# Kernel tuning notes

Hardware: AMD Instinct MI355X
Metric: run time of the kernel (lower is better)

## Reference

```python
"""Hybrid autoregressive decoder trunk, 4 layers.

Even layers: one combined q/k/v projection whose heads are split into two groups.
  - group A (8 heads): stick-breaking attention (no softmax, no positions, strictly causal).
  - group B (8 heads): causal dilated sliding-window attention (LongNet-style mixture of
    (window, dilation) = (128,1), (512,4), (2048,16)); partial rotary (first quarter of head
    dims, theta=500000); the three patterns are merged per position by their softmax
    denominators. Keys are gathered by stride (residue-class split) and attended in banded blocks.
  Head outputs are concatenated and sent through one output projection.
Odd layers: forgetting attention (FoX), 16 heads, data-dependent forget gates from the same
  combined projection; no other positional encoding.
Every layer: pre-RMSNorm mixer + residual, pre-RMSNorm SwiGLU FFN + residual. Final RMSNorm.

Input  x: (BATCH, SEQ, D_MODEL) float32.
Output  : (BATCH, SEQ, D_MODEL).
"""
import jax, jax.numpy as jnp
from jax import lax

D_MODEL = 1024
BATCH = 8
SEQ = 2048
DEPTH = 4

HEAD_DIM = 64
N_HEADS = D_MODEL // HEAD_DIM
N_SB_HEADS = N_HEADS // 2
N_FOX_HEADS = N_HEADS
D_ATTN = N_HEADS * HEAD_DIM
D_FF = -(-8 * D_MODEL // (3 * 256)) * 256
ROPE_THETA = 500000.0
ROT_DIM = HEAD_DIM // 4
Q_BLOCK = 128
DIL_PATTERNS = ((128, 1), (512, 4), (2048, 16))
RMS_EPS = 1e-5
N_EVEN = (DEPTH + 1) // 2
N_ODD = DEPTH // 2


def rms_norm(x, g):
    xf = x.astype(jnp.float32)
    y = xf * lax.rsqrt(jnp.mean(xf * xf, axis=-1, keepdims=True) + RMS_EPS)
    return (y * g.astype(jnp.float32)).astype(x.dtype)


def partial_rotary(x, pos):
    half = ROT_DIM // 2
    inv_freq = ROPE_THETA ** (-jnp.arange(half, dtype=jnp.float32) * 2.0 / ROT_DIM)
    ang = pos[:, None] * inv_freq[None, :]
    cos = jnp.cos(ang)[:, None, :].astype(x.dtype)
    sin = jnp.sin(ang)[:, None, :].astype(x.dtype)
    x1, x2, x_pass = x[..., :half], x[..., half:ROT_DIM], x[..., ROT_DIM:]
    return jnp.concatenate([x1 * cos - x2 * sin, x2 * cos + x1 * sin, x_pass], axis=-1)


def stick_breaking_attention(q, k, v):
    B, H, S, Dh = q.shape
    nb = S // Q_BLOCK
    qb = q.reshape(B, H, nb, Q_BLOCK, Dh).transpose(2, 0, 1, 3, 4)
    kpos = jnp.arange(S)

    def block(args):
        qblk, n = args
        z = jnp.einsum('bhqd,bhkd->bhqk', qblk, k).astype(jnp.float32)
        qpos = n * Q_BLOCK + jnp.arange(Q_BLOCK)
        strict = kpos[None, :] < qpos[:, None]
        log_1m_beta = jnp.where(strict, jax.nn.log_sigmoid(-z), 0.0)
        between = lax.cumsum(log_1m_beta, axis=3, reverse=True) - log_1m_beta
        a = jnp.where(strict, jnp.exp(jax.nn.log_sigmoid(z) + between), 0.0)
        return jnp.einsum('bhqk,bhkd->bhqd', a.astype(v.dtype), v)

    out = lax.map(block, (qb, jnp.arange(nb)))
    return out.transpose(1, 2, 0, 3, 4).reshape(B, H, S, Dh)


def dilated_window_attention(q, k, v, window, dilation):
    B, S, H, Dh = q.shape
    span = window // dilation
    L = S // dilation
    nb = -(-L // span)
    Lp = nb * span

    def to_blocks(t):
        t = t.reshape(B, L, dilation, H, Dh)
        t = jnp.pad(t, ((0, 0), (0, Lp - L), (0, 0), (0, 0), (0, 0)))
        return t.reshape(B, nb, span, dilation, H, Dh)

    def with_prev(t):
        prev = jnp.pad(t[:, :-1], ((0, 0), (1, 0), (0, 0), (0, 0), (0, 0), (0, 0)))
        return jnp.concatenate([prev, t], axis=2)

    qb = to_blocks(q)
    kw = with_prev(to_blocks(k))
    vw = with_prev(to_blocks(v))
    s = jnp.einsum('bnqrhd,bnkrhd->bnrhqk', qb, kw).astype(jnp.float32)
    a = jnp.arange(span)[None, :, None]
    kk = jnp.arange(2 * span)[None, None, :]
    blk = jnp.arange(nb)[:, None, None]
    valid = (kk >= a) & (kk <= a + span) & (blk * span - span + kk >= 0)
    s = jnp.where(valid[None, :, None, None], s, -jnp.inf)
    m = jnp.max(s, axis=-1, keepdims=True)
    p = jnp.exp(s - m)
    l = jnp.sum(p, axis=-1, keepdims=True)
    o = jnp.einsum('bnrhqk,bnkrhd->bnqrhd', (p / l).astype(v.dtype), vw)
    lse = (m + jnp.log(l))[..., 0]
    o = o.reshape(B, Lp, dilation, H, Dh)[:, :L].reshape(B, S, H, Dh)
    lse = lse.transpose(0, 1, 4, 2, 3).reshape(B, Lp, dilation, H)[:, :L].reshape(B, S, H)
    return o, lse


def forgetting_attention(q, k, v, log_f):
    B, H, S, Dh = q.shape
    F = lax.cumsum(log_f, axis=2)
    nb = S // Q_BLOCK
    qb = q.reshape(B, H, nb, Q_BLOCK, Dh).transpose(2, 0, 1, 3, 4)
    Fb = F.reshape(B, H, nb, Q_BLOCK).transpose(2, 0, 1, 3)
    kpos = jnp.arange(S)

    def block(args):
        qblk, Fq, n = args
        z = jnp.einsum('bhqd,bhkd->bhqk', qblk, k).astype(jnp.float32)
        z = z + Fq[..., None] - F[:, :, None, :]
        qpos = n * Q_BLOCK + jnp.arange(Q_BLOCK)
        z = jnp.where(kpos[None, :] <= qpos[:, None], z, -jnp.inf)
        p = jax.nn.softmax(z, axis=-1)
        return jnp.einsum('bhqk,bhkd->bhqd', p.astype(v.dtype), v)

    out = lax.map(block, (qb, Fb, jnp.arange(nb)))
    return out.transpose(1, 2, 0, 3, 4).reshape(B, H, S, Dh)


def even_mixer(h, w_qkv, w_o):
    B, S, _ = h.shape
    scale = HEAD_DIM ** -0.5
    qkv = (h @ w_qkv).reshape(B, S, 3, N_HEADS, HEAD_DIM)
    q, k, v = qkv[:, :, 0], qkv[:, :, 1], qkv[:, :, 2]
    qa = (q[:, :, :N_SB_HEADS] * scale).transpose(0, 2, 1, 3)
    ka = k[:, :, :N_SB_HEADS].transpose(0, 2, 1, 3)
    va = v[:, :, :N_SB_HEADS].transpose(0, 2, 1, 3)
    out_a = stick_breaking_attention(qa, ka, va).transpose(0, 2, 1, 3)
    pos = jnp.arange(S, dtype=jnp.float32)
    qd = partial_rotary(q[:, :, N_SB_HEADS:], pos) * scale
    kd = partial_rotary(k[:, :, N_SB_HEADS:], pos)
    vd = v[:, :, N_SB_HEADS:]
    outs, lses = [], []
    for window, dilation in DIL_PATTERNS:
        o_p, lse_p = dilated_window_attention(qd, kd, vd, window, dilation)
        outs.append(o_p)
        lses.append(lse_p)
    mix = jax.nn.softmax(jnp.stack(lses), axis=0)
    out_b = jnp.einsum('pbsh,pbshd->bshd', mix.astype(vd.dtype), jnp.stack(outs))
    o = jnp.concatenate([out_a, out_b], axis=2).reshape(B, S, D_ATTN)
    return o @ w_o


def odd_mixer(h, w_qkvf, b_forget, w_o):
    B, S, _ = h.shape
    scale = HEAD_DIM ** -0.5
    proj = h @ w_qkvf
    qkv = proj[..., :3 * D_ATTN].reshape(B, S, 3, N_FOX_HEADS, HEAD_DIM)
    f_logit = proj[..., 3 * D_ATTN:] + b_forget
    log_f = jax.nn.log_sigmoid(f_logit.astype(jnp.float32)).transpose(0, 2, 1)
    q = (qkv[:, :, 0] * scale).transpose(0, 2, 1, 3)
    k = qkv[:, :, 1].transpose(0, 2, 1, 3)
    v = qkv[:, :, 2].transpose(0, 2, 1, 3)
    o = forgetting_attention(q, k, v, log_f).transpose(0, 2, 1, 3).reshape(B, S, D_ATTN)
    return o @ w_o


def swiglu(h, w_in, w_out):
    g, u = jnp.split(h @ w_in, 2, axis=-1)
    return (jax.nn.silu(g) * u) @ w_out


def setup_inputs(seed: int = 0) -> dict:
    key = jax.random.key(seed)
    ks = jax.random.split(key, 12)
    f32 = jnp.float32
    res_scale = (2.0 * DEPTH) ** -0.5
    x = jax.random.normal(ks[0], (BATCH, SEQ, D_MODEL), f32)
    norm_mix = 1.0 + 0.02 * jax.random.normal(ks[1], (DEPTH, D_MODEL), f32)
    w_qkv_even = jax.random.normal(ks[2], (N_EVEN, D_MODEL, 3 * D_ATTN), f32) * D_MODEL ** -0.5
    w_o_even = jax.random.normal(ks[3], (N_EVEN, D_ATTN, D_MODEL), f32) * (D_ATTN ** -0.5 * res_scale)
    w_qkvf_odd = jax.random.normal(ks[4], (N_ODD, D_MODEL, 3 * D_ATTN + N_FOX_HEADS), f32) * D_MODEL ** -0.5
    b_forget = jax.random.uniform(ks[5], (N_ODD, N_FOX_HEADS), f32, minval=1.0, maxval=4.0)
    w_o_odd = jax.random.normal(ks[6], (N_ODD, D_ATTN, D_MODEL), f32) * (D_ATTN ** -0.5 * res_scale)
    norm_ffn = 1.0 + 0.02 * jax.random.normal(ks[7], (DEPTH, D_MODEL), f32)
    w_ffn_in = jax.random.normal(ks[8], (DEPTH, D_MODEL, 2 * D_FF), f32) * D_MODEL ** -0.5
    w_ffn_out = jax.random.normal(ks[9], (DEPTH, D_FF, D_MODEL), f32) * (D_FF ** -0.5 * res_scale)
    norm_final = 1.0 + 0.02 * jax.random.normal(ks[10], (D_MODEL,), f32)
    return {"x": x, "norm_mix": norm_mix, "w_qkv_even": w_qkv_even, "w_o_even": w_o_even,
            "w_qkvf_odd": w_qkvf_odd, "b_forget": b_forget, "w_o_odd": w_o_odd,
            "norm_ffn": norm_ffn, "w_ffn_in": w_ffn_in, "w_ffn_out": w_ffn_out,
            "norm_final": norm_final}


def reference(x, norm_mix, w_qkv_even, w_o_even, w_qkvf_odd, b_forget, w_o_odd,
              norm_ffn, w_ffn_in, w_ffn_out, norm_final):
    for layer in range(DEPTH):
        h = rms_norm(x, norm_mix[layer])
        if layer % 2 == 0:
            x = x + even_mixer(h, w_qkv_even[layer // 2], w_o_even[layer // 2])
        else:
            x = x + odd_mixer(h, w_qkvf_odd[layer // 2], b_forget[layer // 2], w_o_odd[layer // 2])
        h = rms_norm(x, norm_ffn[layer])
        x = x + swiglu(h, w_ffn_in[layer], w_ffn_out[layer])
    return rms_norm(x, norm_final)
```

## Files before the change

kernel.hip:

```cpp
#include <hip/hip_runtime.h>
#include <hip/hip_cooperative_groups.h>
#include <cstdio>
#include <cstdint>
namespace cg = cooperative_groups;
namespace pg8 {
#define PG8_LAS __attribute__((address_space(3)))
typedef unsigned short bf16_t;
typedef short bf16x8 __attribute__((ext_vector_type(8)));
typedef float f32x4 __attribute__((ext_vector_type(4)));
typedef unsigned u32x4 __attribute__((ext_vector_type(4)));
constexpr int BM = 256, BK = 64, HALF = 128, HTB = HALF * BK * 2  , STAGE_BYTES = 8 * HTB, NXCD = 8, WGM = 8;

__host__ __device__ __forceinline__ int lds_byte(int r, int c) { const int st = (r >> 4) * 2 + (c >> 5), rr = r & 15, cc = c & 31, ob = rr * 64 + cc * 2; return st * 1024 + (ob ^ (((ob >> 9) & 1) << 5)); }
__host__ __device__ __forceinline__ void stage_rc(int b, int& R, int& C) { const int st = b / 1024, sb = b % 1024, swz = sb ^ (((sb >> 9) & 1) << 5); R = (st >> 1) * 16 + swz / 64; C = (st & 1) * 32 + (swz % 64) / 2; }
__host__ __device__ __forceinline__ int perm32(int rho) { const int n = rho >> 4, i = rho & 15; return 8 * (i >> 2) + 4 * n + (i & 3); }

struct Unit { int pm, pn; };
struct Gemm { const bf16_t* A; const bf16_t* Bt; int M, N, K; };

struct StaticOrder {
    int nM, nN, nwg, G, c;
    __host__ __device__ void init(int M, int N, int G_, int c_) { nM = M / BM; nN = N / BM; nwg = nM * nN; G = G_; c = c_; }
    __host__ __device__ bool next(int i, Unit& u) const {
        const long L = (long)i * G + c; if (L >= nwg) return false;
// ... 167 lines not shown
            PG8_LDB(B0, 1, 0); PG8_LDB(B1, 1, 1); PG8_SCHED; PG8_LDA(At, 1, 0); PG8_STAGE(PG8_SA(0, 1), a2 + hstep, voffA);
            PG8_WAIT_V(8); PG8_WAIT_L(0); PG8_BAR; PG8_MMA(0, 0, At, B0); PG8_MMA(0, 1, At, B1); PG8_BAR; PG8_SCHED;
            PG8_LDA(At, 1, 1); PG8_STAGE(PG8_SB(1, 0), b3, voffB); PG8_STAGE(PG8_SB(1, 1), b3 + hstep, voffB); PG8_STAGE(PG8_SA(1, 0), a3, voffA);
            PG8_WAIT_V(8); PG8_WAIT_L(0); PG8_BAR; PG8_MMA(1, 0, At, B0); PG8_MMA(1, 1, At, B1); PG8_BAR; PG8_SCHED;
            } else {
            PG8_LDB(B0, 0, 0); PG8_SCHED; PG8_LDA(At, 0, 0); PG8_STAGE(PG8_SA(1, 1), a1 + hstep, voffA);
            PG8_WAIT_L(8); PG8_BAR; PG8_WAIT_L(0); PG8_MMA(0, 0, At, B0); PG8_BAR; PG8_SCHED;
            PG8_LDB(B1, 0, 1); PG8_STAGE(PG8_SB(0, 0), b2, voffB);
            PG8_BAR; PG8_WAIT_L(0); PG8_MMA(0, 1, At, B1); PG8_BAR;
            PG8_LDA(At, 0, 1); PG8_STAGE(PG8_SA(0, 0), a2, voffA);
            PG8_BAR; PG8_WAIT_L(0); PG8_MMA(1, 0, At, B0); PG8_BAR; PG8_SCHED;
            PG8_STAGE(PG8_SB(0, 1), b2 + hstep, voffB);
            PG8_WAIT_V(6); PG8_BAR; PG8_MMA(1, 1, At, B1); PG8_BAR;
            PG8_LDB(B0, 1, 0); PG8_SCHED; PG8_LDA(At, 1, 0); PG8_STAGE(PG8_SA(0, 1), a2 + hstep, voffA);
            PG8_WAIT_L(8); PG8_BAR; PG8_WAIT_L(0); PG8_MMA(0, 0, At, B0); PG8_BAR; PG8_SCHED;
            PG8_LDB(B1, 1, 1); PG8_STAGE(PG8_SB(1, 0), b3, voffB);
            PG8_BAR; PG8_WAIT_L(0); PG8_MMA(0, 1, At, B1); PG8_BAR;
            PG8_LDA(At, 1, 1); PG8_STAGE(PG8_SA(1, 0), a3, voffA);
            PG8_BAR; PG8_WAIT_L(0); PG8_MMA(1, 0, At, B0); PG8_BAR; PG8_SCHED;
            PG8_STAGE(PG8_SB(1, 1), b3 + hstep, voffB);
            PG8_WAIT_V(6); PG8_BAR; PG8_MMA(1, 1, At, B1); PG8_BAR;
            }
        }
        if constexpr (ALIGN_EPI) { if (wr == 0) PG8_BAR; }
        if constexpr (!Epi::AFTER_DRAIN) { E(acc, cur, wr, wc, fr, fq); S.done(cur); }
        if (!has_next) break;
#pragma unroll
        for (int a = 0; a < 2; ++a)
#pragma unroll
            for (int b = 0; b < 2; ++b)
#pragma unroll
                for (int m = 0; m < 4; ++m)
#pragma unroll
                    for (int n = 0; n < 2; ++n) acc[a][b][m][n] = (f32x4){0.f, 0.f, 0.f, 0.f};
        cur = nxt; cA = nA; cB = nB; ++ui;
        if constexpr (ALIGN_EPI) { if (wr == 1) PG8_BAR; }
    }
    PG8_WAIT_V(0);
    if constexpr (!ALIGN_EPI) { if (wr == 0) PG8_BAR; }
    PG8_BAR;
    if constexpr (Epi::AFTER_DRAIN) { E.fused(acc, cur, wr, wc, fr, fq, lds, wid, lane); S.done(cur); }
#undef PG8_SA
#undef PG8_SB
#undef PG8_STAGE
#undef PG8_LDA
#undef PG8_LDB
#undef PG8_MMA
#undef PG8_WAIT_V
#undef PG8_WAIT_L
#undef PG8_BAR
#undef PG8_SCHED
}
}

#define LAS __attribute__((address_space(3)))
typedef unsigned short bf16_t;
typedef short bf16x8 __attribute__((ext_vector_type(8)));
typedef short s16x4 __attribute__((ext_vector_type(4)));
typedef float f32x4 __attribute__((ext_vector_type(4)));
typedef float f32x16 __attribute__((ext_vector_type(16)));
typedef unsigned u32x4 __attribute__((ext_vector_type(4)));
typedef unsigned u32x2 __attribute__((ext_vector_type(2)));

constexpr int NB = 8, SEQ = 2048, DM = 1024, MTOK = NB * SEQ, DFF = 2816, NLAYER = 4, QKV_LD = 3072;
constexpr int NWAVES = 8, NTHR = 512;
constexpr float LOG2E = 1.4426950408889634f;
constexpr int LDS_BYTES = 147456;
constexpr int VROW = 192;
constexpr int VTILE = 32 * VROW;
constexpr int LDS_F = 49152;
constexpr int NPHASE = 2 + 5 * NLAYER;
constexpr int LDS_MISC = 131072;

constexpr size_t MiB = 1u << 20;
constexpr size_t SZ_WQKV = (size_t)3072 * 1024 * 2, SZ_WO = (size_t)1024 * 1024 * 2, SZ_WI = (size_t)5632 * 1024 * 2, SZ_WOUT = (size_t)1024 * 2816 * 2;
constexpr size_t SZ_WLAYER = SZ_WQKV + SZ_WO + SZ_WI + SZ_WOUT;
constexpr size_t WS_W = 0;
constexpr size_t WS_XB = 104 * MiB;
constexpr size_t WS_XRES = WS_XB + 32 * MiB;
constexpr size_t WS_QKV = WS_XRES + 64 * MiB;
constexpr size_t WS_ATT = WS_QKV + 96 * MiB;
constexpr size_t WS_SMALL = WS_ATT + 32 * MiB;
constexpr size_t WS_ROWSS = WS_SMALL;
constexpr size_t WS_ROT = WS_ROWSS + (size_t)9 * MTOK * 4;
constexpr size_t WS_WF = WS_ROT + (size_t)2048 * 16 * 4;
constexpr size_t WS_LOCF = WS_WF + (size_t)2 * 16 * 1024 * 4;
constexpr size_t WS_TOTF = WS_LOCF + (size_t)128 * 2048 * 4;
constexpr size_t WS_LSE = WS_TOTF + (size_t)128 * 32 * 4;
constexpr size_t WS_BAR = WS_LSE + (size_t)2 * MTOK * 8 * 4;
constexpr size_t WS_END = WS_BAR + 16384;
static_assert(SZ_WLAYER * 4 <= 104 * MiB, "weights fit");

struct Args {
    const float* x; const float* norm_mix; const float* w_qkv_even; const float* w_o_even; const float* w_qkvf_odd; const float* b_forget; const float* w_o_odd;
    const float* norm_ffn; const float* w_ffn_in; const float* w_ffn_out; const float* norm_final;
    float* out; unsigned char* ws; int ph_lo, ph_hi;
};

__device__ __forceinline__ unsigned f2bf(float f) { unsigned u = __builtin_bit_cast(unsigned, f); return (u + 0x7fffu + ((u >> 16) & 1u)) >> 16; }
__device__ __forceinline__ unsigned pk2(float lo, float hi) { return f2bf(lo) | (f2bf(hi) << 16); }
__device__ __forceinline__ unsigned cvtpk(float lo, float hi) { unsigned r; asm volatile("v_cvt_pk_bf16_f32 %0, %1, %2" : "=v"(r) : "v"(lo), "v"(hi)); return r; }
__device__ __forceinline__ float wave_sum(float v) {
#pragma unroll
    for (int o = 1; o < 64; o <<= 1) v += __shfl_xor(v, o);
    return v;
}
// ... 199 lines not shown
                for (int r = 0; r < 16; ++r) { const int ki = key0 + 16 * (r >> 3) + (r & 7); if (ki >= qi) { L[r] = 0.f; s[r] = -1e30f; } }
            }
            float sA = ((L[0] + L[1]) + (L[2] + L[3])) + ((L[4] + L[5]) + (L[6] + L[7]));
            float sB = ((L[8] + L[9]) + (L[10] + L[11])) + ((L[12] + L[13]) + (L[14] + L[15]));
            const float pA = __shfl_xor(sA, 32), pB = __shfl_xor(sB, 32);
            const float offA = sB + pB + (hh == 0 ? pA : 0.f), offB = (hh == 0 ? pB : 0.f);
            float run = R + offA;
#pragma unroll
            for (int e = 7; e >= 0; --e) { const float lr = L[e]; s[e] = __builtin_amdgcn_exp2f(s[e] + run); run += lr; }
            run = R + offB;
#pragma unroll
            for (int e = 15; e >= 8; --e) { const float lr = L[e]; s[e] = __builtin_amdgcn_exp2f(s[e] + run); run += lr; }
            R += (sA + sB) + (pA + pB);
        }
        { u32x4 w0, w1;
          w0.x = cvtpk(s[0], s[1]); w0.y = cvtpk(s[2], s[3]); w0.z = cvtpk(s[4], s[5]); w0.w = cvtpk(s[6], s[7]);
          w1.x = cvtpk(s[8], s[9]); w1.y = cvtpk(s[10], s[11]); w1.z = cvtpk(s[12], s[13]); w1.w = cvtpk(s[14], s[15]);
          pb[0] = __builtin_bit_cast(bf16x8, w0); pb[1] = __builtin_bit_cast(bf16x8, w1); }
        asm volatile("" ::: "memory");
#pragma unroll
        for (int db = 0; db < 2; ++db)
#pragma unroll
            for (int kk = 0; kk < 2; ++kk) {
                const s16x4 lo4 = vtr(vr + (16 * kk) * VROW + 64 * db), hi4 = vtr(vr + (16 * kk + 4) * VROW + 64 * db);
                const bf16x8 av = {lo4[0], lo4[1], lo4[2], lo4[3], hi4[0], hi4[1], hi4[2], hi4[3]};
                O[db] = __builtin_amdgcn_mfma_f32_32x32x16_bf16(av, pb[kk], O[db], 0, 0, 0);
            }
        asm volatile("s_waitcnt lgkmcnt(0)" ::: "memory");
        } else { asm volatile("s_waitcnt lgkmcnt(0)" ::: "memory"); O[0][0] += __builtin_bit_cast(float, (int)kc[0][0]) ; }
        if (MODE == 2) { if (__builtin_amdgcn_ballot_w64(R >= -160.f) == 0ull) break; }
        kb = kbn;
    }
#undef AT_ISSUE
    asm volatile("s_waitcnt vmcnt(0)" ::: "memory");
    if (MODE != 2) {
        l += __shfl_xor(l, 32);
        const float inv = 1.0f / l;
#pragma unroll
        for (int r = 0; r < 16; ++r) { O[0][r] *= inv; O[1][r] *= inv; }
        lse2 = m + __builtin_amdgcn_logf(l);
    }
}

__device__ __forceinline__ void store_o_bf16(const f32x16 (&O)[2], bf16_t* att_row  , int hh) {
#pragma unroll
    for (int db = 0; db < 2; ++db)
#pragma unroll
        for (int i = 0; i < 4; ++i) {
            u32x2 w; w.x = cvtpk(O[db][4 * i], O[db][4 * i + 1]); w.y = cvtpk(O[db][4 * i + 2], O[db][4 * i + 3]);
            *(u32x2*)(att_row + 32 * db + 8 * i + 4 * hh) = w;
        }
}

template <int DBG>
__device__ __forceinline__ void fox_phase(const Args& a, LAS unsigned char* lds, int vwg, int G) {
    const int tid = otid(), lane = tid & 63, wave = __builtin_amdgcn_readfirstlane(tid >> 6), n = lane & 31, hh = lane >> 5;
    const bf16_t* qkv = (const bf16_t*)(a.ws + WS_QKV); bf16_t* att = (bf16_t*)(a.ws + WS_ATT);
    const float* locF = (const float*)(a.ws + WS_LOCF); const float* totF = (const float*)(a.ws + WS_TOTF);
    LAS float* Fs = (LAS float*)(lds + LDS_F); LAS float* pre = Fs + 2048;
    LAS unsigned char* vlds = lds + wave * VTILE;
    for (int j = vwg; j < 256; j += G) {
        const int bh = j >> 1, b = bh >> 4, h = bh & 15;
        __syncthreads();
        if (tid < 32) { float p = 0.f; for (int s = 0; s < tid; ++s) p += totF[bh * 32 + s]; pre[tid] = p; }
        __syncthreads();
        for (int t = tid; t < 2048; t += NTHR) Fs[t] = locF[(size_t)bh * 2048 + t] + pre[t >> 6];
        __syncthreads();
        const bf16_t* base = qkv + (size_t)(b * SEQ) * QKV_LD + h * 64;
        for (int ui = 0; ui < 4; ++ui) {
            const int u = (j & 1) ? ((ui < 2) ? 2 + ui : 7 - ui) : ((ui < 2) ? ui : 9 - ui);
            const int qt = 8 * u + wave;
            f32x16 O[2]; float lse;
            attn_task<0, DBG>(base, base + 1024, base + 2048, (size_t)QKV_LD, 32 * qt, 0, qt, vlds, Fs, O, lse);
            store_o_bf16(O, att + (size_t)(b * SEQ + 32 * qt + n) * DM + h * 64, hh);
        }
    }
}

template <int PART>
__device__ __forceinline__ void even_attn_phase(const Args& a, LAS unsigned char* lds, int vwg, int G) {
    const int tid = otid(), lane = tid & 63, wave = __builtin_amdgcn_readfirstlane(tid >> 6), n = lane & 31, hh = lane >> 5;
    const bf16_t* qkv = (const bf16_t*)(a.ws + WS_QKV); bf16_t* att = (bf16_t*)(a.ws + WS_ATT);
    float* part = a.out;
    float* plse = (float*)(a.ws + WS_LSE);
    LAS unsigned char* vlds = lds + wave * VTILE;
    const LAS float* nof = (const LAS float*)lds;
    for (int j = vwg; j < 256; j += G) {
        const int bh = j >> 2, b = bh >> 3, hl = bh & 7, c = j & 3;
        if (PART & 1) { const bf16_t* base = qkv + (size_t)(b * SEQ) * QKV_LD + hl * 64;
          for (int ui = 0; ui < 2; ++ui) {
              const int u = ui ? 7 - c : c, qt = 8 * u + wave;
              f32x16 O[2]; float lse;
              attn_task<2>(base, base + 1024, base + 2048, (size_t)QKV_LD, 32 * qt, 0, qt, vlds, nof, O, lse);
              store_o_bf16(O, att + (size_t)(b * SEQ + 32 * qt + n) * DM + hl * 64, hh);
          } }
        if (!(PART & 2)) continue;
        const bf16_t* base = qkv + (size_t)(b * SEQ) * QKV_LD + (8 + hl) * 64;
        for (int p = 0; p < 2; ++p) {
            const int dil = p ? 4 : 1;
            for (int ti = 0; ti < 2; ++ti) {
                const int task = wave + 8 * ti;
                const int res = p ? (task & 3) : 0, tile = p ? (task >> 2) : task;
                const int q0 = (p ? 128 * c : 512 * c) + 32 * tile;
                const int kbh = q0 >> 5, kbl = kbh - 4 < 0 ? 0 : kbh - 4;
                const bf16_t* bp = base + (size_t)res * QKV_LD;
                f32x16 O[2]; float lse;
                attn_task<1>(bp, bp + 1024, bp + 2048, (size_t)dil * QKV_LD, q0, kbl, kbh, vlds, nof, O, lse);
                const int tok = res + dil * (q0 + n);
                float* pr = part + ((size_t)p * MTOK + (size_t)(b * SEQ + tok)) * 512 + hl * 64;
#pragma unroll
                for (int db = 0; db < 2; ++db)
#pragma unroll
                    for (int i = 0; i < 4; ++i) *(f32x4*)(pr + 32 * db + 8 * i + 4 * hh) = (f32x4){O[db][4 * i], O[db][4 * i + 1], O[db][4 * i + 2], O[db][4 * i + 3]};
                if (hh == 0) plse[((size_t)p * MTOK + (size_t)(b * SEQ + tok)) * 8 + hl] = lse;
            }
        }
        __syncthreads();
        for (int ti = 0; ti < 2; ++ti) {
            const int res = wave + 8 * ti, q0 = 32 * c;
            const bf16_t* bp = base + (size_t)res * QKV_LD;
            f32x16 O[2]; float lse3;
            attn_task<1>(bp, bp + 1024, bp + 2048, (size_t)16 * QKV_LD, q0, 0, c, vlds, nof, O, lse3);
            const int tok = res + 16 * (q0 + n); const size_t grow = (size_t)(b * SEQ + tok);
            const float l1 = plse[grow * 8 + hl], l2 = plse[((size_t)MTOK + grow) * 8 + hl];
            const float mx = fmaxf(lse3, fmaxf(l1, l2));
            float w1 = __builtin_amdgcn_exp2f(l1 - mx), w2 = __builtin_amdgcn_exp2f(l2 - mx), w3 = __builtin_amdgcn_exp2f(lse3 - mx);
            const float inv = 1.0f / (w1 + w2 + w3); w1 *= inv; w2 *= inv; w3 *= inv;
// ... 101 lines not shown
#ifndef DBG_FOX
#define DBG_FOX 0
#endif
#ifndef REP_QKV
#define REP_QKV 1
#endif
#ifndef REP_FG
#define REP_FG 1
#endif
#ifndef REP_FFI
#define REP_FFI 1
#endif
#ifndef REP_PRO
#define REP_PRO 1
#endif
#ifndef REP_SYNC
#define REP_SYNC 1
#endif
#ifndef REP_FOX
#define REP_FOX 1
#endif
#ifndef REP_EVEN
#define REP_EVEN 1
#endif
__global__ void __launch_bounds__(NTHR, 2) fwd_kernel(Args a) {
    extern __shared__ __attribute__((aligned(16))) unsigned char lds_raw[];
    LAS unsigned char* lds = (LAS unsigned char*)lds_raw;
    cg::grid_group grid = cg::this_grid();
    const int G = gridDim.x, vwg = blockIdx.x;
    unsigned char* ws = a.ws;
    bf16_t* xb = (bf16_t*)(ws + WS_XB); float* xres = (float*)(ws + WS_XRES); bf16_t* qkv = (bf16_t*)(ws + WS_QKV); bf16_t* hid = (bf16_t*)(ws + WS_QKV);
    bf16_t* att = (bf16_t*)(ws + WS_ATT); float* rowss = (float*)(ws + WS_ROWSS); const float* rot = (const float*)(ws + WS_ROT);
    unsigned* barw = (unsigned*)(ws + WS_BAR);
    volatile LAS unsigned* bst = (volatile LAS unsigned*)(lds + LDS_MISC);
    if (threadIdx.x == 0) { bst[0] = 0u; bst[1] = 0u; }
    if (blockIdx.x == 0) { for (int i = threadIdx.x; i < XCD_BAR_WORDS; i += NTHR) barw[i] = 0u; }
    __syncthreads();
    XcdBarrier bar; bar.bar = barw; bar.x = 0; bar.st = bst;
    bool posted = false;
    for (int ph = a.ph_lo; ph < a.ph_hi; ++ph) {
        if (ph == 0) { for (int rep = 0; rep < REP_PRO; ++rep) { prologue(a, lds, vwg, G); __syncthreads(); } }
        else if (ph == NPHASE - 1) final_phase(a, vwg, G);
        else {
            const int l = (ph - 1) / 5, sp = (ph - 1) % 5;
            const bf16_t* wl = (const bf16_t*)(ws + WS_W + (size_t)l * SZ_WLAYER);
            const bf16_t* w_qkv = wl; const bf16_t* w_o = (const bf16_t*)((const unsigned char*)wl + SZ_WQKV);
            const bf16_t* w_in = (const bf16_t*)((const unsigned char*)wl + SZ_WQKV + SZ_WO); const bf16_t* w_out = (const bf16_t*)((const unsigned char*)wl + SZ_WQKV + SZ_WO + SZ_WI);
            if (sp == 0) {
                pg8::Gemm g{xb, w_qkv, MTOK, 3072, 1024}; pg8::StaticOrder S; S.init(MTOK, 3072, G, vwg);
                pg8::EpiQKV E{qkv, rowss + (size_t)(2 * l) * MTOK, rot, (l & 1) ? 0 : 1};
                for (int rep = 0; rep < REP_QKV; ++rep) { pg8::gemm_phase<pg8::EpiQKV, pg8::StaticOrder, true, true>(lds, g, S, E); __syncthreads(); }
                if (l & 1) { for (int rep = 0; rep < REP_FG; ++rep) { __syncthreads(); fgate_phase(a, l >> 1, lds, vwg, G); } }
            } else if (sp == 1) {
                if (l & 1) { if (DBG_FOX) { fox_phase<DBG_FOX>(a, lds, vwg, G); __syncthreads(); } fox_phase<0>(a, lds, vwg, G); } else { if (DBG_EVEN) { even_attn_phase<DBG_EVEN>(a, lds, vwg, G); __syncthreads(); } even_attn_phase<3>(a, lds, vwg, G); }
            } else if (sp == 2) {
                pg8::Gemm g{att, w_o, MTOK, 1024, 1024}; pg8::StaticOrder S; S.init(MTOK, 1024, G, vwg);
                pg8::EpiResid E{l == 0 ? a.x : xres, xres, xb, rowss + (size_t)(2 * l + 1) * MTOK};
                pg8::gemm_phase<pg8::EpiResid, pg8::StaticOrder, true, true>(lds, g, S, E);
            } else if (sp == 3) {
                pg8::Gemm g{xb, w_in, MTOK, 5632, 1024}; pg8::StaticOrder S; S.init(MTOK, 5632, G, vwg);
                pg8::EpiSwiGLU E{hid, rowss + (size_t)(2 * l + 1) * MTOK};
                for (int rep = 0; rep < REP_FFI; ++rep) { pg8::gemm_phase<pg8::EpiSwiGLU, pg8::StaticOrder, true, true>(lds, g, S, E); __syncthreads(); }
            } else {
                pg8::Gemm g{hid, w_out, MTOK, 1024, 2816}; pg8::StaticOrder S; S.init(MTOK, 1024, G, vwg);
                pg8::EpiResid E{xres, xres, xb, rowss + (size_t)(2 * l + 2) * MTOK};
                pg8::gemm_phase<pg8::EpiResid, pg8::StaticOrder, true, true>(lds, g, S, E);
            }
        }
        if (ph + 1 < a.ph_hi) {
            if (!posted) { grid.sync(); bar = xcd_barrier_post(barw, bst); posted = true; }
            else { for (int rep = 0; rep < REP_SYNC; ++rep) xcd_barrier(bar); }
        }
    }
}

#ifndef N_LAUNCH_MODE
#define N_LAUNCH_MODE 1
#endif

extern "C" void kernel_launch(void* const* d_in, const int* in_sizes, int n_in, void* d_out, int out_size, void* d_ws, size_t ws_size, hipStream_t stream) {
    static int grid = 0;
    if (grid == 0) {
        if (n_in != 11 || out_size != MTOK * DM || ws_size < WS_END) { fprintf(stderr, "kernel_launch: unexpected sizes n_in %d out %d ws %zu (need %zu)\n", n_in, out_size, ws_size, (size_t)WS_END); grid = -1; return; }
        int dev = 0, cus = 0, per_cu = 0;
        hipGetDevice(&dev); hipDeviceGetAttribute(&cus, hipDeviceAttributeMultiprocessorCount, dev);
        if (hipFuncSetAttribute((const void*)fwd_kernel, hipFuncAttributeMaxDynamicSharedMemorySize, LDS_BYTES) != hipSuccess) { fprintf(stderr, "kernel_launch: hipFuncSetAttribute failed\n"); grid = -1; return; }
        if (hipOccupancyMaxActiveBlocksPerMultiprocessor(&per_cu, (const void*)fwd_kernel, NTHR, LDS_BYTES) != hipSuccess || per_cu < 1) { fprintf(stderr, "kernel_launch: occupancy query says %d\n", per_cu); per_cu = 1; }
        (void)hipGetLastError();
        grid = cus * 1;
        fprintf(stderr, "kernel_launch: grid %d (cus %d, per_cu %d)\n", grid, cus, per_cu);
    }
    if (grid < 0) return;
    Args a{};
    a.x = (const float*)d_in[0]; a.norm_mix = (const float*)d_in[1]; a.w_qkv_even = (const float*)d_in[2]; a.w_o_even = (const float*)d_in[3];
    a.w_qkvf_odd = (const float*)d_in[4]; a.b_forget = (const float*)d_in[5]; a.w_o_odd = (const float*)d_in[6]; a.norm_ffn = (const float*)d_in[7];
    a.w_ffn_in = (const float*)d_in[8]; a.w_ffn_out = (const float*)d_in[9]; a.norm_final = (const float*)d_in[10];
    a.out = (float*)d_out; a.ws = (unsigned char*)d_ws;
#if N_LAUNCH_MODE == 1
    a.ph_lo = 0; a.ph_hi = NPHASE;
    void* args[] = {&a};
    hipError_t e = hipLaunchCooperativeKernel((const void*)fwd_kernel, dim3(grid), dim3(NTHR), args, LDS_BYTES, stream);
    if (e != hipSuccess) fprintf(stderr, "cooperative launch failed: %s (grid %d)\n", hipGetErrorString(e), grid);
#else
    for (int ph = 0; ph < NPHASE; ++ph) {
        a.ph_lo = ph; a.ph_hi = ph + 1;
        hipLaunchKernelGGL(fwd_kernel, dim3(grid), dim3(NTHR), LDS_BYTES, stream, a);
    }
// ... 3 lines not shown
```

Measured before the change: 2.699 ms.

## Replace FoX attention with workgroup-cooperative, software-pipelined attention unit

The per-wave FoX attention task is replaced by a new attention body in which the whole workgroup shares K/V tiles. Those tiles are loaded into a triple-buffered LDS ring via direct global-to-LDS DMA, and QK^T MFMAs are interleaved with the exp/pack work and PV MFMAs of the previous tile. Softmax rescaling is lazy: the output is rescaled only when the row max exceeds a threshold. This aims to cut redundant per-wave K/V loads and hide memory and exp latency behind matrix work. In exchange it adds heavy hand scheduling and inline asm, plus threshold-based rescaling that could affect numerics.

```diff
diff --git a/kernel.hip b/kernel.hip
--- a/kernel.hip
+++ b/kernel.hip
@@ -243,6 +243,232 @@
 #undef PG8_SCHED
 }
 }
+#include <hip/hip_bf16.h>
+#include <cmath>
+namespace attn_body {
+using bf16=__hip_bfloat16;
+using bf16x8=__attribute__((ext_vector_type(8)))short;
+using s16x4=__attribute__((ext_vector_type(4)))short;
+using f32x16=__attribute__((ext_vector_type(16)))float;
+using u32x4=__attribute__((ext_vector_type(4)))unsigned;
+using f32x4_t=__attribute__((ext_vector_type(4)))float;
+constexpr int BATCH=8,NHEAD=16,SEQ=2048,D=64,DM=3072,DMO=1024;
+constexpr int NW=8,QBLK=32,QB=QBLK*NW,KVBLK=64,NQB=SEQ/QB;
+constexpr int ATTN_PITCH=DM, ATTN_UNIT_ROWS=QB;
+__device__ __forceinline__ int crow(int r,int hi){return (r&3)+8*(r>>2)+4*hi;}
+#define SBAR() __builtin_amdgcn_sched_barrier(0)
+__device__ __forceinline__ void cmask(f32x16&p0,f32x16&p1,int jb,int qrel,int hi){
+  const float NEG=-INFINITY; int kb=64*jb+4*hi;
+  #pragma unroll
+  for(int r=0;r<16;++r){int kv=kb+(r&3)+8*(r>>2); if(kv>qrel)p0[r]=NEG; if(kv+32>qrel)p1[r]=NEG;}
+}
+
+constexpr int NSLOT=3, SLOTB=8192;
+constexpr int LDS_K=0, LDS_V=NSLOT*SLOTB, LDS_WS=2*NSLOT*SLOTB, LDS_OST=LDS_WS+NW*64*4, LDS_BYTES=LDS_OST+NW*4096;
+constexpr float C2=0.125f*1.4426950408889634f;
+__device__ __forceinline__ void glds16(const void*gsrc,unsigned lds_dst){unsigned keep;
+  asm volatile("s_mov_b32 %0, m0\n\ts_mov_b32 m0, %2\n\ts_nop 0\n\tglobal_load_lds_dwordx4 %1, off\n\ts_mov_b32 m0, %0":"=&s"(keep):"v"(gsrc),"s"(lds_dst):"memory");}
+__device__ __forceinline__ float max3f(float a,float b,float c){float r;asm("v_max3_f32 %0, %1, %2, %3":"=v"(r):"v"(a),"v"(b),"v"(c));return r;}
+__device__ __forceinline__ float max2f(float a,float b){float r;asm("v_max_f32_e32 %0, %1, %2":"=v"(r):"v"(a),"v"(b));return r;}
+__device__ __forceinline__ float fadd_s(float a,float b){float r;asm("v_add_f32_e32 %0, %1, %2":"=v"(r):"v"(a),"v"(b));return r;}
+__device__ __forceinline__ float fsub_s(float a,float b){float r;asm("v_sub_f32_e32 %0, %1, %2":"=v"(r):"v"(a),"v"(b));return r;}
+typedef float f32x2_t __attribute__((ext_vector_type(2))); typedef __bf16 bf16x2_t __attribute__((ext_vector_type(2)));
+__device__ __forceinline__ unsigned cvtpk_s(float lo,float hi){f32x2_t v={lo,hi};bf16x2_t b=__builtin_convertvector(v,bf16x2_t);return __builtin_bit_cast(unsigned,b);}
+#define WAIT_BAR(N) asm volatile("s_waitcnt vmcnt(" #N ") lgkmcnt(0)\n\ts_barrier":::"memory")
+
+__device__ __forceinline__ void qkt(f32x16&p0,f32x16&p1,const char*Kslot,const bf16x8*qr,int r32,int hi){
+  const char*kb=Kslot+hi*1024+r32*16;
+  #pragma unroll
+  for(int d0=0;d0<4;++d0){
+    const bf16x8 b0=*reinterpret_cast<const bf16x8*>(kb+d0*2048);
+    const bf16x8 b1=*reinterpret_cast<const bf16x8*>(kb+d0*2048+512);
+    p0=__builtin_amdgcn_mfma_f32_32x32x16_bf16(b0,qr[d0],p0,0,0,0);p1=__builtin_amdgcn_mfma_f32_32x32x16_bf16(b1,qr[d0],p1,0,0,0);}
+}
+typedef __attribute__((address_space(3))) const char* lds_cptr;
+typedef short v4i16_t __attribute__((ext_vector_type(4)));
+__device__ __forceinline__ void kload8(bf16x8*kf,lds_cptr kp){
+  kf[0]=*(const __attribute__((address_space(3))) bf16x8*)(kp);      kf[1]=*(const __attribute__((address_space(3))) bf16x8*)(kp+512);
+  kf[2]=*(const __attribute__((address_space(3))) bf16x8*)(kp+2048); kf[3]=*(const __attribute__((address_space(3))) bf16x8*)(kp+2560);
+  kf[4]=*(const __attribute__((address_space(3))) bf16x8*)(kp+4096); kf[5]=*(const __attribute__((address_space(3))) bf16x8*)(kp+4608);
+  kf[6]=*(const __attribute__((address_space(3))) bf16x8*)(kp+6144); kf[7]=*(const __attribute__((address_space(3))) bf16x8*)(kp+6656);
+}
+__device__ __forceinline__ void kload2(bf16x8*kf,lds_cptr kp,int j){ kf[2*j]=*(const __attribute__((address_space(3))) bf16x8*)(kp+j*2048); kf[2*j+1]=*(const __attribute__((address_space(3))) bf16x8*)(kp+j*2048+512); }
+__device__ __forceinline__ s16x4 vtr(lds_cptr p){ return __builtin_bit_cast(s16x4,__builtin_amdgcn_ds_read_tr16_b64_v4i16((__attribute__((address_space(3))) v4i16_t*)p)); }
+__device__ __forceinline__ float rowmax(const f32x16&p0,const f32x16&p1){
+  float a=max3f(p0[0],p0[1],p1[0]),b=max3f(p0[2],p0[3],p1[1]);a=max3f(a,p1[2],p1[3]);
+  #pragma unroll
+  for(int r=4;r<16;r+=4){a=max3f(a,p0[r],p0[r+1]);b=max3f(b,p0[r+2],p0[r+3]);a=max3f(a,p1[r],p1[r+1]);b=max3f(b,p1[r+2],p1[r+3]);}
+  const float m=max2f(a,b);
+  auto rr=__builtin_amdgcn_permlane32_swap(__float_as_uint(m),__float_as_uint(m),false,false);
+  return max2f(__uint_as_float(rr[0]),__uint_as_float(rr[1]));
+}
+__device__ __forceinline__ void pv(f32x16*o,int vb,bf16x8 pa0,bf16x8 pa1,bf16x8 pa2,bf16x8 pa3){
+  #pragma unroll
+  for(int d0=0;d0<2;++d0){s16x4 lo[4],hi[4];
+    #pragma unroll
+    for(int ks=0;ks<4;++ks){
+      asm volatile("ds_read_b64_tr_b16 %0,%1 offset:%c2":"=&v"(lo[ks]):"v"(vb),"i"(d0*4096+ks*1024):"memory");
+      asm volatile("ds_read_b64_tr_b16 %0,%1 offset:%c2":"=&v"(hi[ks]):"v"(vb),"i"(d0*4096+ks*1024+512):"memory");}
+    asm volatile("s_waitcnt lgkmcnt(0)":::"memory");SBAR();
+    #define PK(k) (bf16x8){lo[k][0],lo[k][1],lo[k][2],lo[k][3],hi[k][0],hi[k][1],hi[k][2],hi[k][3]}
+    o[d0]=__builtin_amdgcn_mfma_f32_32x32x16_bf16(pa0,PK(0),o[d0],0,0,0);
+    o[d0]=__builtin_amdgcn_mfma_f32_32x32x16_bf16(pa1,PK(1),o[d0],0,0,0);
+    o[d0]=__builtin_amdgcn_mfma_f32_32x32x16_bf16(pa2,PK(2),o[d0],0,0,0);
+    o[d0]=__builtin_amdgcn_mfma_f32_32x32x16_bf16(pa3,PK(3),o[d0],0,0,0);
+    #undef PK
+  }
+}
+
+#ifndef ATTN_STORE16
+#define ATTN_STORE16(p,v) (*(u32x4*)(p)=(v))
+#endif
+template<int THRL> __device__ __forceinline__ void attn_unit(int b,int h,int qb,const bf16*Q,const bf16*__restrict__ K,const bf16*__restrict__ V,bf16*O,char*shm,const __attribute__((address_space(3))) float*Fs){
+  int tid_=threadIdx.x; asm volatile("":"+v"(tid_)); const int tid=tid_,lane=tid&63,r32=lane&31,hi=lane>>5;   const int wid=__builtin_amdgcn_readfirstlane(tid>>6);
+  const long rowbase=(long)b*SEQ; const int q0=qb*QB;
+  const bf16*Qw=Q+(rowbase+q0+wid*QBLK)*DM+h*D;
+  const bf16*Kh=K+rowbase*DM+h*D,*Vh=V+rowbase*DM+h*D;
+  const unsigned lds0=(unsigned)(uintptr_t)shm;
+  float*wsf=(float*)(shm+LDS_WS)+wid*64;
+  const bf16*ksrc=Kh+(long)lane*DM+wid*8;
+  const bf16*vsrc=Vh+(long)(16*(wid&3)+(lane>>2))*DM+(wid>>2)*32+(lane&3)*8;
+  const unsigned kdst=lds0+LDS_K+wid*1024, vdst=lds0+LDS_V+wid*1024;
+  #define DMA_K(t,slot) glds16(ksrc+(long)(t)*KVBLK*DM,(unsigned)__builtin_amdgcn_readfirstlane(kdst+(slot)))
+  #define DMA_V(t,slot) glds16(vsrc+(long)(t)*KVBLK*DM,(unsigned)__builtin_amdgcn_readfirstlane(vdst+(slot)))
+  const int vb0=(int)(lds0+LDS_V)+((lane>>4)&1)*32+(lane&3)*8+(4*hi+((lane&15)>>2))*64;
+  const char*Kbase=shm+LDS_K; bf16x8 kf[8];
+  const lds_cptr shm3=(lds_cptr)shm; const lds_cptr kp0=shm3+LDS_K+hi*1024+r32*16; const lds_cptr vp0=shm3+LDS_V+((lane>>4)&1)*32+(lane&3)*8+(4*hi+((lane&15)>>2))*64;
+  const int NT=(q0+QB)/KVBLK;
+  DMA_K(0,0);DMA_V(0,0);DMA_K(1,SLOTB);
+  bf16x8 qr[4];
+  #pragma unroll
+  for(int d0=0;d0<4;++d0)qr[d0]=*reinterpret_cast<const bf16x8*>(&Qw[(long)r32*DM+d0*16+hi*8]);
+  float mhat=0.f,l_reg=0.f;f32x16 o[2];o[0]=f32x16{};o[1]=f32x16{};
+  const int qrel=wid*QBLK+r32;
+  const float Fq=Fs[q0+qrel];
+  #define BIAS(C0,C1,t) do{ const __attribute__((address_space(3))) f32x4_t*fk_=(const __attribute__((address_space(3))) f32x4_t*)(Fs+64*(t)+4*hi); const float fb_=Fq-mhat; \
+    _Pragma("unroll") for(int g_=0;g_<4;++g_){ const f32x4_t a_=fk_[2*g_], b_=fk_[8+2*g_]; \
+      _Pragma("unroll") for(int e_=0;e_<4;++e_){ C0[4*g_+e_]=fb_-a_[e_]; C1[4*g_+e_]=fb_-b_[e_]; } } }while(0)
+  #define CMASK(P0,P1,t) do{int jb_=(t)-(NT-4); if(jb_>=0)cmask(P0,P1,jb_,qrel,hi);}while(0)
+  bool resc=false;
+  #define START(P0,P1) do{ const float rm=rowmax(P0,P1); resc=false; \
+    { const float dl=rm; mhat=fadd_s(mhat,dl); \
+      _Pragma("unroll") for(int r=0;r<16;++r){P0[r]=fsub_s(P0[r],dl);P1[r]=fsub_s(P1[r],dl);} \
+      } \
+    _Pragma("unroll") for(int r=0;r<16;++r)P0[r]=__builtin_amdgcn_exp2f(P0[r]); }while(0)
+  #define RESC() do{ if(resc){ asm volatile("s_waitcnt lgkmcnt(0)":::"memory"); \
+      _Pragma("unroll") for(int d_=0;d_<2;++d_) _Pragma("unroll") for(int r=0;r<16;++r)o[d_][r]*=wsf[crow(r,hi)]; } }while(0)
+  f32x16 pA0,pA1,pB0,pB1;
+  int sl_prev=0,sl_cur=0,sl_next=SLOTB;
+  #define ROT() do{sl_prev=sl_cur;sl_cur=sl_next;sl_next=(sl_next==(NSLOT-1)*SLOTB)?0:sl_next+SLOTB;}while(0)
+  DMA_K(2,2*SLOTB);
+  WAIT_BAR(3);
+  BIAS(pA0,pA1,0); qkt(pA0,pA1,Kbase,qr,r32,hi);asm volatile("s_nop 15\n\ts_nop 7":"+v"(pA0),"+v"(pA1));CMASK(pA0,pA1,0);
+  START(pA0,pA1);
+  _Pragma("unroll") for(int r=0;r<16;++r)pA1[r]=__builtin_amdgcn_exp2f(pA1[r]);
+  WAIT_BAR(0);
+  DMA_K(3,0);DMA_V(1,SLOTB);
+  ROT();
+  kload8(kf,kp0+sl_cur);
+  WAIT_BAR(2);
+  s16x4 vlo[8],vhi[8]; u32x4 pw0,pw1,pw2,pw3;
+  #define PKW(P,B) cvtpk_s(P[B],P[B+1])
+  #define PAF(k) __builtin_bit_cast(bf16x8,pw##k)
+  #define VFR(i) (bf16x8){vlo[i][0],vlo[i][1],vlo[i][2],vlo[i][3],vhi[i][0],vhi[i][1],vhi[i][2],vhi[i][3]}
+  #define PIN(x) asm volatile("":"+v"(x))
+  #define MX3(a,b,c) __builtin_fmaxf(__builtin_fmaxf((a),(b)),(c))
+  #define GAPA(MF,A0,A1,A2,A3,W0,W1,PW) do{ MF; sacc+=A0; sacc+=A1; sacc+=A2; sacc+=A3; PIN(sacc); W0; W1; PIN(PW); SBAR(); }while(0)
+  #define EX(v) __builtin_amdgcn_exp2f(v)
+  #define GAPB(MF,X,B) do{ MF; X[B]=EX(X[B]); X[B+1]=EX(X[B+1]); X[B+2]=EX(X[B+2]); X[B+3]=EX(X[B+3]); PIN(X); SBAR(); }while(0)
+  #define VRD(i) do{ vlo[i]=vtr(vp_+(((i)>>2)*4096+((i)&3)*1024)); vhi[i]=vtr(vp_+(((i)>>2)*4096+((i)&3)*1024+512)); }while(0)
+  #define KRD(G,j) do{ if(G){ kload2(kf,kp0+sl_next,j); SBAR(); } }while(0)
+  #define STEP(C0,C1,P0,P1,t,GK,GV,GL) do{ SBAR(); BIAS(C0,C1,t); \
+    const lds_cptr vp_=vp0+sl_prev; \
+    VRD(0); SBAR(); float sacc=(P0[0]+P0[1]); \
+    GAPA(C0=__builtin_amdgcn_mfma_f32_32x32x16_bf16(kf[0],qr[0],C0,0,0,0), P0[2],P0[3],P0[4],P0[5],     pw0[0]=PKW(P0,0), pw0[1]=PKW(P0,2), pw0); \
+    VRD(4); SBAR(); GAPA(C1=__builtin_amdgcn_mfma_f32_32x32x16_bf16(kf[1],qr[0],C1,0,0,0), P0[6],P0[7],P0[8],P0[9],     pw0[2]=PKW(P0,4), pw0[3]=PKW(P0,6), pw0); \
+    VRD(1); SBAR(); GAPA(C0=__builtin_amdgcn_mfma_f32_32x32x16_bf16(kf[2],qr[1],C0,0,0,0),   P0[10],P0[11],P0[12],P0[13], pw1[0]=PKW(P0,8), pw1[1]=PKW(P0,10), pw1); \
+    VRD(5); SBAR(); GAPA(C1=__builtin_amdgcn_mfma_f32_32x32x16_bf16(kf[3],qr[1],C1,0,0,0),   P0[14],P0[15],P1[0],P1[1],   pw1[2]=PKW(P0,12),pw1[3]=PKW(P0,14), pw1); \
+    VRD(2); SBAR(); GAPA(C0=__builtin_amdgcn_mfma_f32_32x32x16_bf16(kf[4],qr[2],C0,0,0,0),   P1[2],P1[3],P1[4],P1[5],     pw2[0]=PKW(P1,0), pw2[1]=PKW(P1,2), pw2); \
+    VRD(6); SBAR(); GAPA(C1=__builtin_amdgcn_mfma_f32_32x32x16_bf16(kf[5],qr[2],C1,0,0,0),   P1[6],P1[7],P1[8],P1[9],     pw2[2]=PKW(P1,4), pw2[3]=PKW(P1,6), pw2); \
+    VRD(3); SBAR(); GAPA(C0=__builtin_amdgcn_mfma_f32_32x32x16_bf16(kf[6],qr[3],C0,0,0,0),   P1[10],P1[11],P1[12],P1[13], pw3[0]=PKW(P1,8), pw3[1]=PKW(P1,10), pw3); \
+    VRD(7); SBAR(); GAPA(C1=__builtin_amdgcn_mfma_f32_32x32x16_bf16(kf[7],qr[3],C1,0,0,0),   P1[14],P1[15],0.f,0.f,       pw3[2]=PKW(P1,12),pw3[3]=PKW(P1,14), pw3); \
+    l_reg+=sacc; \
+    if(GK){DMA_K((t)+3,sl_cur);} if(GV){DMA_V((t)+1,sl_next);} \
+    CMASK(C0,C1,t); \
+    { float a=MX3(C0[0],C0[1],C1[0]),b=MX3(C0[2],C0[3],C1[1]); a=MX3(a,C1[2],C1[3]); \
+      _Pragma("unroll") for(int r=4;r<16;r+=4){a=MX3(a,C0[r],C0[r+1]);b=MX3(b,C0[r+2],C0[r+3]);a=MX3(a,C1[r],C1[r+1]);b=MX3(b,C1[r+2],C1[r+3]);} \
+      float rm=__builtin_fmaxf(a,b); { auto rr=__builtin_amdgcn_permlane32_swap(__float_as_uint(rm),__float_as_uint(rm),false,false); rm=__builtin_fmaxf(__uint_as_float(rr[0]),__uint_as_float(rr[1])); } \
+      resc=false; \
+      if(__builtin_expect(__any(rm>(float)THRL),0)){ const float dl=__builtin_fmaxf(rm,0.f); mhat+=dl; \
+        _Pragma("unroll") for(int r=0;r<16;++r){C0[r]-=dl;C1[r]-=dl;} \
+        const float f=__builtin_amdgcn_exp2f(-dl); l_reg*=f; if(hi==0)wsf[r32]=f; resc=true; } } \
+    SBAR(); \
+    GAPB(o[0]=__builtin_amdgcn_mfma_f32_32x32x16_bf16(PAF(0),VFR(0),o[0],0,0,0), C0,0); \
+    GAPB(o[1]=__builtin_amdgcn_mfma_f32_32x32x16_bf16(PAF(0),VFR(4),o[1],0,0,0), C0,4); \
+    KRD(GL,0); GAPB(o[0]=__builtin_amdgcn_mfma_f32_32x32x16_bf16(PAF(1),VFR(1),o[0],0,0,0), C0,8); \
+    KRD(GL,1); GAPB(o[1]=__builtin_amdgcn_mfma_f32_32x32x16_bf16(PAF(1),VFR(5),o[1],0,0,0), C0,12); \
+    KRD(GL,2); GAPB(o[0]=__builtin_amdgcn_mfma_f32_32x32x16_bf16(PAF(2),VFR(2),o[0],0,0,0), C1,0); \
+    KRD(GL,3); GAPB(o[1]=__builtin_amdgcn_mfma_f32_32x32x16_bf16(PAF(2),VFR(6),o[1],0,0,0), C1,4); \
+    GAPB(o[0]=__builtin_amdgcn_mfma_f32_32x32x16_bf16(PAF(3),VFR(3),o[0],0,0,0), C1,8); \
+    GAPB(o[1]=__builtin_amdgcn_mfma_f32_32x32x16_bf16(PAF(3),VFR(7),o[1],0,0,0), C1,12); \
+    }while(0)
+  int t=1;
+  #undef CMASK
+  #define CMASK(P0,P1,t) do{}while(0)
+  for(;t+5<NT;t+=2){
+    STEP(pB0,pB1,pA0,pA1,t,true,true,true);     WAIT_BAR(2); RESC(); ROT();
+    STEP(pA0,pA1,pB0,pB1,t+1,true,true,true);   WAIT_BAR(2); RESC(); ROT();
+  }
+  #undef CMASK
+  #define CMASK(P0,P1,t) do{int jb_=(t)-(NT-4); if(jb_>=0)cmask(P0,P1,jb_,qrel,hi);}while(0)
+  #define ENDW(tt) do{ if((tt)+3<NT){WAIT_BAR(2);} else if((tt)+2<NT){WAIT_BAR(1);} else {WAIT_BAR(0);} }while(0)
+  for(;t+1<NT;t+=2){
+    STEP(pB0,pB1,pA0,pA1,t,(t+3<NT),(t+1<NT),(t+1<NT));       ENDW(t);   RESC(); ROT();
+    STEP(pA0,pA1,pB0,pB1,t+1,(t+4<NT),(t+2<NT),(t+2<NT));     ENDW(t+1); RESC(); ROT();
+  }
+  STEP(pB0,pB1,pA0,pA1,NT-1,false,false,false); RESC();
+  { float sacc=pB0[0]+pB0[1]; _Pragma("unroll") for(int r=2;r<16;++r)sacc+=pB0[r]; _Pragma("unroll") for(int r=0;r<16;++r)sacc+=pB1[r]; l_reg+=sacc;
+    pw0=(u32x4){PKW(pB0,0),PKW(pB0,2),PKW(pB0,4),PKW(pB0,6)};pw1=(u32x4){PKW(pB0,8),PKW(pB0,10),PKW(pB0,12),PKW(pB0,14)};pw2=(u32x4){PKW(pB1,0),PKW(pB1,2),PKW(pB1,4),PKW(pB1,6)};pw3=(u32x4){PKW(pB1,8),PKW(pB1,10),PKW(pB1,12),PKW(pB1,14)};
+    SBAR(); pv(o,vb0+sl_cur,PAF(0),PAF(1),PAF(2),PAF(3)); }
+  #undef PKW
+  #undef PAF
+  #undef VFR
+  #undef PIN
+  #undef MX3
+  #undef GAPA
+  #undef GAPB
+  #undef EX
+  #undef VRD
+  #undef KRD
+  #undef STEP
+  #undef ENDW
+  {auto rr=__builtin_amdgcn_permlane32_swap(__float_as_uint(l_reg),__float_as_uint(l_reg),false,false);l_reg=__uint_as_float(rr[0])+__uint_as_float(rr[1]);}
+  if(hi==0)wsf[32+r32]=l_reg;asm volatile("s_waitcnt lgkmcnt(0)":::"memory");
+  float rli[16];
+  #pragma unroll
+  for(int r=0;r<16;++r)rli[r]=__builtin_amdgcn_rcpf(wsf[32+crow(r,hi)]);
+  bf16*Ow=O+(rowbase+q0+wid*QBLK)*DMO+h*D;
+  { bf16*stg=(bf16*)(shm+LDS_OST)+wid*2048;
+    #pragma unroll
+    for(int r=0;r<16;++r){const int orow=crow(r,hi);
+      #pragma unroll
+      for(int d0=0;d0<2;++d0)stg[orow*64+d0*32+r32]=__float2bfloat16(o[d0][r]*rli[r]);}
+    asm volatile("s_waitcnt lgkmcnt(0)":::"memory");
+    #pragma unroll
+    for(int i=0;i<4;++i){const int row=i*8+(lane>>3),ch=lane&7; const u32x4 v=*(const u32x4*)(stg+row*64+ch*8); ATTN_STORE16(Ow+(long)row*DMO+ch*8,v);} }
+  asm volatile("s_waitcnt lgkmcnt(0)\n\ts_barrier":::"memory");
+  #undef DMA_K
+  #undef DMA_V
+  #undef CMASK
+  #undef START
+  #undef RESC
+  #undef ROT
+  #undef BIAS
+}
+constexpr int ATTN_LDS_BYTES=LDS_BYTES;
+#undef SBAR
+#undef WAIT_BAR
+}
 
 #define LAS __attribute__((address_space(3)))
 typedef unsigned short bf16_t;
@@ -548,13 +774,12 @@
         }
 }
 
-template <int DBG>
-__device__ __forceinline__ void fox_phase(const Args& a, LAS unsigned char* lds, int vwg, int G) {
-    const int tid = otid(), lane = tid & 63, wave = __builtin_amdgcn_readfirstlane(tid >> 6), n = lane & 31, hh = lane >> 5;
+constexpr int LDS_FOXF = 90112;
+__device__ __forceinline__ void fox_phase(const Args& a, unsigned char* lds_gen, LAS unsigned char* lds, int vwg, int G) {
+    const int tid = otid();
     const bf16_t* qkv = (const bf16_t*)(a.ws + WS_QKV); bf16_t* att = (bf16_t*)(a.ws + WS_ATT);
     const float* locF = (const float*)(a.ws + WS_LOCF); const float* totF = (const float*)(a.ws + WS_TOTF);
-    LAS float* Fs = (LAS float*)(lds + LDS_F); LAS float* pre = Fs + 2048;
-    LAS unsigned char* vlds = lds + wave * VTILE;
+    LAS float* Fs = (LAS float*)(lds + LDS_FOXF); LAS float* pre = Fs + 2048;
     for (int j = vwg; j < 256; j += G) {
         const int bh = j >> 1, b = bh >> 4, h = bh & 15;
         __syncthreads();
@@ -562,13 +787,9 @@
         __syncthreads();
         for (int t = tid; t < 2048; t += NTHR) Fs[t] = locF[(size_t)bh * 2048 + t] + pre[t >> 6];
         __syncthreads();
-        const bf16_t* base = qkv + (size_t)(b * SEQ) * QKV_LD + h * 64;
         for (int ui = 0; ui < 4; ++ui) {
             const int u = (j & 1) ? ((ui < 2) ? 2 + ui : 7 - ui) : ((ui < 2) ? ui : 9 - ui);
-            const int qt = 8 * u + wave;
-            f32x16 O[2]; float lse;
-            attn_task<0, DBG>(base, base + 1024, base + 2048, (size_t)QKV_LD, 32 * qt, 0, qt, vlds, Fs, O, lse);
-            store_o_bf16(O, att + (size_t)(b * SEQ + 32 * qt + n) * DM + h * 64, hh);
+            attn_body::attn_unit<8>(b, h, u, (const attn_body::bf16*)qkv, (const attn_body::bf16*)(qkv + 1024), (const attn_body::bf16*)(qkv + 2048), (attn_body::bf16*)att, (char*)lds_gen, Fs);
         }
     }
 }
@@ -776,7 +997,7 @@
                 for (int rep = 0; rep < REP_QKV; ++rep) { pg8::gemm_phase<pg8::EpiQKV, pg8::StaticOrder, true, true>(lds, g, S, E); __syncthreads(); }
                 if (l & 1) { for (int rep = 0; rep < REP_FG; ++rep) { __syncthreads(); fgate_phase(a, l >> 1, lds, vwg, G); } }
             } else if (sp == 1) {
-                if (l & 1) { if (DBG_FOX) { fox_phase<DBG_FOX>(a, lds, vwg, G); __syncthreads(); } fox_phase<0>(a, lds, vwg, G); } else { if (DBG_EVEN) { even_attn_phase<DBG_EVEN>(a, lds, vwg, G); __syncthreads(); } even_attn_phase<3>(a, lds, vwg, G); }
+                if (l & 1) { fox_phase(a, lds_raw, lds, vwg, G); } else { if (DBG_EVEN) { even_attn_phase<DBG_EVEN>(a, lds, vwg, G); __syncthreads(); } even_attn_phase<3>(a, lds, vwg, G); }
             } else if (sp == 2) {
                 pg8::Gemm g{att, w_o, MTOK, 1024, 1024}; pg8::StaticOrder S; S.init(MTOK, 1024, G, vwg);
                 pg8::EpiResid E{l == 0 ? a.x : xres, xres, xb, rowss + (size_t)(2 * l + 1) * MTOK};
```

After: 2.472 ms. 1.09x faster.
